# Kernel optimization log

Measured on AMD Instinct MI355X. Metric: run time of the kernel, lower is better.

Reference implementation:

```python
import jax, jax.numpy as jnp
from jax import lax

D_MODEL = 1024
BATCH = 2
SEQ = 16384
DEPTH = 4

GRID_W = 64
CTX_LEN = 256
N_MIXERS = 3
N_LRU = (DEPTH + 2) // 3
N_MLSTM = (DEPTH + 1) // 3
N_RWKV = DEPTH // 3

LRU_WIDTH = 1280
LRU_BLOCKS = 10
LRU_BS = LRU_WIDTH // LRU_BLOCKS
LRU_C = 8.0
CONV_W = 4

MLSTM_HEADS = 8
MLSTM_DK = 128
MLSTM_DV = 256
MLSTM_QK = MLSTM_HEADS * MLSTM_DK
MLSTM_WIDTH = MLSTM_HEADS * MLSTM_DV
MLSTM_CHUNK = 64

RWKV_HEAD = 64
RWKV_WIDTH = D_MODEL
RWKV_HEADS = RWKV_WIDTH // RWKV_HEAD
DECAY_RANK = 64
ICL_RANK = 64
GN_EPS = 64e-5
NORM_EPS = 1e-6


def rmsnorm(x, g):
    xf = x.astype(jnp.float32)
    y = xf * lax.rsqrt(jnp.mean(xf * xf, axis=-1, keepdims=True) + NORM_EPS)
    return (y * g.astype(jnp.float32)).astype(x.dtype)


def ada_params(cond, w, b):
    m = jax.nn.silu(cond) @ w + b
    return jnp.split(m, 3, axis=-1)


def centred_dwconv(u, w, b):
    k = w.shape[0]
    left = k // 2
    t = u.shape[1]
    up = jnp.pad(u, ((0, 0), (left, k - 1 - left), (0, 0)))
    out = b
    for j in range(k):
        out = out + up[:, j:j + t] * w[j]
    return out


def rglru_coeffs(u, gate_w, gate_b, lam):
    bsz, t, e = u.shape
    uf = u.astype(jnp.float32)
    ub = uf.reshape(bsz, t, LRU_BLOCKS, LRU_BS)
    gates = jnp.einsum('btnj,dgnjk->dgbtnk', ub, gate_w.astype(jnp.float32)).reshape(2, 2, bsz, t, e)
    gates = jax.nn.sigmoid(gates + gate_b[:, :, None, None, :].astype(jnp.float32))
    r, i = gates[:, 0], gates[:, 1]
    log_a = -LRU_C * jax.nn.softplus(-lam.astype(jnp.float32))[:, None, None, :] * r
    a = jnp.exp(log_a)
    b = jnp.sqrt(-jnp.expm1(2.0 * log_a)) * (i * uf[None])
    return a, b


def linear_scan(a, b, h0, reverse):
    def step(h, ab):
        h = ab[0] * h + ab[1]
        return h, h
    h_last, hs = lax.scan(step, h0, (jnp.moveaxis(a, 1, 0), jnp.moveaxis(b, 1, 0)), reverse=reverse)
    return jnp.moveaxis(hs, 0, 1), h_last


def rglru_bidir(a, b, h0):
    hf, lf = linear_scan(a[0], b[0], h0[0], False)
    hb, lb = linear_scan(a[1], b[1], h0[1], True)
    return hf + hb, jnp.stack([lf, lb])


def lru_mixer(hc, hx, w_in, conv_w, conv_b, gate_w, gate_b, lam, w_out, with_ctx):
    def coeffs(h):
        u, z = jnp.split(h @ w_in, 2, axis=-1)
        a, b = rglru_coeffs(centred_dwconv(u, conv_w, conv_b), gate_w, gate_b, lam)
        return a, b, z
    ac, bc, zc = coeffs(hc)
    h0 = jnp.zeros((2, hc.shape[0], LRU_WIDTH), jnp.float32)
    yc, state_c = rglru_bidir(ac, bc, h0)
    ax, bx, zx = coeffs(hx)
    yx, _ = rglru_bidir(ax, bx, state_c)
    out_x = (yx.astype(hx.dtype) * jax.nn.silu(zx)) @ w_out
    out_c = ((yc.astype(hc.dtype) * jax.nn.silu(zc)) @ w_out) if with_ctx else None
    return out_c, out_x


def mlstm_proj(h, w_in, gate_b):
    bsz, t, _ = h.shape
    splits = [MLSTM_QK, 2 * MLSTM_QK, 2 * MLSTM_QK + MLSTM_WIDTH, 2 * MLSTM_QK + 2 * MLSTM_WIDTH]
    q, k, v, z, g = jnp.split(h @ w_in, splits, axis=-1)
    heads = lambda y, d: y.reshape(bsz, t, MLSTM_HEADS, d).transpose(0, 2, 1, 3).astype(jnp.float32)
    q = heads(q, MLSTM_DK)
    k = heads(k, MLSTM_DK) * (MLSTM_DK ** -0.5)
    v = heads(v, MLSTM_DV)
    g = g.reshape(bsz, t, 2, 2, MLSTM_HEADS).astype(jnp.float32) + gate_b.astype(jnp.float32)
    g = g.transpose(2, 3, 0, 4, 1)
    log_i = g[:, 0]
    log_f = jax.nn.log_sigmoid(g[:, 1])
    return q, k, v, z, log_i, log_f


def mlstm_chunk_scan(q, k, v, log_i, log_f, state):
    bsz, nh, t, _ = q.shape
    L = MLSTM_CHUNK
    nc = t // L
    chunks = lambda y: jnp.moveaxis(y.reshape(bsz, nh, nc, L, *y.shape[3:]), 2, 0)
    causal = jnp.tril(jnp.ones((L, L), dtype=bool))

    def step(carry, inp):
        C, n, m = carry
        qc, kc, vc, ic, fc = inp
        bcum = jnp.cumsum(fc, axis=-1)
        logw = jnp.where(causal, bcum[..., :, None] - bcum[..., None, :] + ic[..., None, :], -jnp.inf)
        g = bcum + m[..., None]
        m_t = jnp.maximum(g, jnp.max(logw, axis=-1))
        s = jnp.einsum('bhtd,bhsd->bhts', qc, kc) * jnp.exp(logw - m_t[..., None])
        inter = jnp.exp(g - m_t)
        num = jnp.einsum('bhts,bhsv->bhtv', s, vc) + inter[..., None] * jnp.einsum('bhtd,bhdv->bhtv', qc, C)
        den = jnp.sum(s, axis=-1) + inter * jnp.einsum('bhtd,bhd->bht', qc, n)
        h = num / jnp.maximum(jnp.abs(den), jnp.exp(-m_t))[..., None]
        m_new = m_t[..., -1]
        wgt = jnp.exp(bcum[..., -1:] - bcum + ic - m_new[..., None])
        decay = jnp.exp(bcum[..., -1] + m - m_new)
        C = decay[..., None, None] * C + jnp.einsum('bhs,bhsd,bhsv->bhdv', wgt, kc, vc)
        n = decay[..., None] * n + jnp.einsum('bhs,bhsd->bhd', wgt, kc)
        return (C, n, m_new), h

    state, hs = lax.scan(step, state, (chunks(q), chunks(k), chunks(v), chunks(log_i), chunks(log_f)))
    return jnp.moveaxis(hs, 0, 2).reshape(bsz, nh, t, -1), state


def mlstm_bidir(q, k, v, log_i, log_f, states):
    flip = lambda y: jnp.flip(y, axis=2)
    hf, sf = mlstm_chunk_scan(q, k, v, log_i[0], log_f[0], states[0])
    hb, sb = mlstm_chunk_scan(flip(q), flip(k), flip(v), flip(log_i[1]), flip(log_f[1]), states[1])
    return hf + flip(hb), (sf, sb)


def mlstm_zero_state(bsz):
    return (jnp.zeros((bsz, MLSTM_HEADS, MLSTM_DK, MLSTM_DV), jnp.float32),
            jnp.zeros((bsz, MLSTM_HEADS, MLSTM_DK), jnp.float32),
            jnp.zeros((bsz, MLSTM_HEADS), jnp.float32))


def mlstm_mixer(hc, hx, w_in, gate_b, norm_g, w_out, with_ctx):
    def finish(hsum, z):
        bsz, _, t, _ = hsum.shape
        hn = hsum * lax.rsqrt(jnp.mean(hsum * hsum, axis=-1, keepdims=True) + NORM_EPS)
        hn = hn.transpose(0, 2, 1, 3).reshape(bsz, t, MLSTM_WIDTH) * norm_g
        return (hn.astype(z.dtype) * jax.nn.silu(z)) @ w_out
    qc, kc, vc, zc, ic, fc = mlstm_proj(hc, w_in, gate_b)
    zero = mlstm_zero_state(hc.shape[0])
    hcs, states_c = mlstm_bidir(qc, kc, vc, ic, fc, (zero, zero))
    qx, kx, vx, zx, ix, fx = mlstm_proj(hx, w_in, gate_b)
    hxs, _ = mlstm_bidir(qx, kx, vx, ix, fx, states_c)
    return (finish(hcs, zc) if with_ctx else None), finish(hxs, zx)


def shift_grid(h, rows):
    bsz, t, d = h.shape
    q = d // 4
    g = h.reshape(bsz, rows, GRID_W, d)
    left = jnp.pad(g[:, :, :-1, :q], ((0, 0), (0, 0), (1, 0), (0, 0)))
    right = jnp.pad(g[:, :, 1:, q:2 * q], ((0, 0), (0, 0), (0, 1), (0, 0)))
    up = jnp.pad(g[:, :-1, :, 2 * q:3 * q], ((0, 0), (1, 0), (0, 0), (0, 0)))
    down = jnp.pad(g[:, 1:, :, 3 * q:], ((0, 0), (0, 1), (0, 0), (0, 0)))
    return jnp.concatenate([left, right, up, down], axis=-1).reshape(bsz, t, d)


def shift_seq(h):
    half = h.shape[-1] // 2
    prev = jnp.pad(h[:, :-1, :half], ((0, 0), (1, 0), (0, 0)))
    nxt = jnp.pad(h[:, 1:, half:], ((0, 0), (0, 1), (0, 0)))
    return jnp.concatenate([prev, nxt], axis=-1)


def rwkv7_prep(h, shifted, mu, w_rkvz, w0, w1, w2, a0, a1, a2, k_k, k_a):
    hd = lambda y: y.reshape(*y.shape[:-1], RWKV_HEADS, RWKV_HEAD).astype(jnp.float32)
    xs = h[None] + (shifted - h)[None] * mu[:, None, None, :]
    r, k, v, z = jnp.einsum('gbtd,gde->gbte', xs[:4], w_rkvz)
    w_pre = w0[:, None, None, :] + jnp.einsum('xbtr,xre->xbte', jnp.tanh(jnp.einsum('btd,xdr->xbtr', xs[4], w1)), w2)
    decay = jnp.exp(-jnp.exp(-jax.nn.softplus(-w_pre.astype(jnp.float32)) - 0.5))
    a = jax.nn.sigmoid(a0[:, None, None, :] + jnp.einsum('xbtr,xre->xbte', jnp.einsum('btd,xdr->xbtr', xs[5], a1), a2))
    kk = hd(k * k_k)
    kk = kk / jnp.maximum(jnp.sqrt(jnp.sum(kk * kk, axis=-1, keepdims=True)), 1e-12)
    k_dir = k[None] * (1.0 + (a - 1.0) * k_a)
    return hd(r), hd(decay), kk, hd(a), hd(k_dir), hd(v), z


def rwkv7_scan(r, w, kk, a, k, v, s0, reverse):
    tm = lambda y: jnp.moveaxis(y, 1, 0)
    def step(s, inp):
        r_t, w_t, kk_t, a_t, k_t, v_t = inp
        s = (s * w_t[..., None, :]
             - jnp.einsum('bhvk,bhk->bhv', s, kk_t)[..., None] * (kk_t * a_t)[..., None, :]
             + v_t[..., :, None] * k_t[..., None, :])
        return s, jnp.einsum('bhvk,bhk->bhv', s, r_t)
    s_last, ys = lax.scan(step, s0, tuple(tm(y) for y in (r, w, kk, a, k, v)), reverse=reverse)
    return jnp.moveaxis(ys, 0, 1), s_last


def rwkv7_mixer(hc, hx, rows, mu, w_rkvz, w0, w1, w2, a0, a1, a2, k_k, k_a, r_k, ln_g, ln_b, w_out, with_ctx):
    def run(h, shifted, states):
        r, w, kk, a, k, v, z = rwkv7_prep(h, shifted, mu, w_rkvz, w0, w1, w2, a0, a1, a2, k_k, k_a)
        yf, sf = rwkv7_scan(r, w[0], kk, a[0], k[0], v, states[0], False)
        yb, sb = rwkv7_scan(r, w[1], kk, a[1], k[1], v, states[1], True)
        return (yf + yb, r, k, v, z), jnp.stack([sf, sb])

    def finish(y, r, k, v, z):
        mean = jnp.mean(y, axis=-1, keepdims=True)
        var = jnp.mean(jnp.square(y - mean), axis=-1, keepdims=True)
        y = ((y - mean) * lax.rsqrt(var + GN_EPS) * ln_g.reshape(RWKV_HEADS, RWKV_HEAD)
             + ln_b.reshape(RWKV_HEADS, RWKV_HEAD))
        bonus = jnp.sum(r[None] * k * r_k.reshape(RWKV_HEADS, RWKV_HEAD), axis=(0, -1))[..., None] * v
        y = (y + bonus).reshape(z.shape)
        return (y.astype(z.dtype) * jax.nn.silu(z)) @ w_out

    s0 = jnp.zeros((2, hc.shape[0], RWKV_HEADS, RWKV_HEAD, RWKV_HEAD), jnp.float32)
    parts_c, states_c = run(hc, shift_seq(hc), s0)
    parts_x, _ = run(hx, shift_grid(hx, rows), states_c)
    return (finish(*parts_c) if with_ctx else None), finish(*parts_x)


def setup_inputs(seed: int = 0) -> dict:
    key = jax.random.key(seed)
    ks = iter(jax.random.split(key, 40))
# ... rest of the reference not shown
```

## Files before the change

### kernel.hip

```cpp
#include <hip/hip_runtime.h>
#include <hip/hip_bf16.h>
#include <hip/hip_cooperative_groups.h>
#include <cstdio>
#include <cstring>
#include <type_traits>
namespace cg = cooperative_groups;

#ifndef DUP
#define DUP 0
#endif
#ifndef MEGA
#define MEGA 1
#endif

typedef unsigned short bfr;
using bf16x8 = __attribute__((ext_vector_type(8))) short;
using f32x4 = __attribute__((ext_vector_type(4))) float;

#define R_ 33280
#define BT_ 16640
#define NCH_ 260

#define OFF_XC 0ull
#define OFF_MOD 2097152ull
// ... 537 lines not shown
#pragma unroll
    for (int e = 0; e < 8; e++) acc[e] = cb[ch + e];
#pragma unroll
    for (int t = 0; t < 4; t++) { int oo = o + t - 2; if (oo < s0 || oo >= e0) continue;
      uint4 u = *(const uint4*)(U + (size_t)(row + t - 2) * 1280 + ch); const float* w = cw + t * 1280 + ch;
      acc[0] += w[0] * blo(u.x); acc[1] += w[1] * bhi(u.x); acc[2] += w[2] * blo(u.y); acc[3] += w[3] * bhi(u.y);
      acc[4] += w[4] * blo(u.z); acc[5] += w[5] * bhi(u.z); acc[6] += w[6] * blo(u.w); acc[7] += w[7] * bhi(u.w); }
    *(uint4*)(UC + (size_t)row * 1280 + ch) = uint4{pk2(acc[0], acc[1]), pk2(acc[2], acc[3]), pk2(acc[4], acc[5]), pk2(acc[6], acc[7])};
  }
}
__device__ __forceinline__ void ph_lru_s1(const P& p, int d) {
  const unsigned* AB = (const unsigned*)(p.ACT + A_AB); float2* AGG = (float2*)(p.ACT + A_AGG);
  const int t = ltid();
  for (int it = blockIdx.x * 8 + (t >> 6); it < 2600; it += gridDim.x * 8) {
    int b = it / 1300, r = it % 1300, cc = r / 5, ch = (r % 5) * 256 + (t & 63) * 4;
    float P0 = 1.f, Q0 = 0.f, P1 = 1.f, Q1 = 0.f, P2 = 1.f, Q2 = 0.f, P3 = 1.f, Q3 = 0.f;
#pragma unroll 8
    for (int q = 0; q < 64; q++) { uint4 u = *(const uint4*)(AB + (size_t)rowmap(d, b, cc * 64 + q) * 1280 + ch);
      float a0 = 1.f - bhi(u.x), a1 = 1.f - bhi(u.y), a2 = 1.f - bhi(u.z), a3 = 1.f - bhi(u.w);
      P0 *= a0; Q0 = a0 * Q0 + blo(u.x); P1 *= a1; Q1 = a1 * Q1 + blo(u.y); P2 *= a2; Q2 = a2 * Q2 + blo(u.z); P3 *= a3; Q3 = a3 * Q3 + blo(u.w); }
    float4* ag = (float4*)(AGG + (size_t)(b * NCH_ + cc) * 1280 + ch); ag[0] = float4{P0, Q0, P1, Q1}; ag[1] = float4{P2, Q2, P3, Q3};
  }
}
__device__ __forceinline__ void ph_lru_s2(const P& p) {
  const float2* AGG = (const float2*)(p.ACT + A_AGG); float* CAR = (float*)(p.ACT + A_CAR);
  for (int it = blockIdx.x; it < 5; it += gridDim.x) {
    int idx = it * 512 + ltid(), b = idx / 1280, ch = idx % 1280; float h = 0.f;
#pragma unroll 20
    for (int cc = 0; cc < NCH_; cc++) { size_t o = (size_t)(b * NCH_ + cc) * 1280 + ch; float2 a = AGG[o]; CAR[o] = h; h = a.x * h + a.y; }
  }
}
__device__ __forceinline__ void ph_lru_s3(const P& p, int d) {
  const unsigned* AB = (const unsigned*)(p.ACT + A_AB); const float* CAR = (const float*)(p.ACT + A_CAR);
  bfr* HF = (bfr*)(p.ACT + A_HF); bfr* Z = (bfr*)(p.ACT + A_Z);
  const int t = ltid();
  for (int it = blockIdx.x * 8 + (t >> 6); it < 2600; it += gridDim.x * 8) {
    int b = it / 1300, r = it % 1300, cc = r / 5, ch = (r % 5) * 256 + (t & 63) * 4;
    float4 h = *(const float4*)(CAR + (size_t)(b * NCH_ + cc) * 1280 + ch);
#pragma unroll 8
    for (int q = 0; q < 64; q++) { size_t o = (size_t)rowmap(d, b, cc * 64 + q) * 1280 + ch; uint4 u = *(const uint4*)(AB + o);
      h.x = (1.f - bhi(u.x)) * h.x + blo(u.x); h.y = (1.f - bhi(u.y)) * h.y + blo(u.y); h.z = (1.f - bhi(u.z)) * h.z + blo(u.z); h.w = (1.f - bhi(u.w)) * h.w + blo(u.w);
      if (d == 0) *(uint2*)(HF + o) = uint2{pk2(h.x, h.y), pk2(h.z, h.w)};
      else { uint2 hf = *(const uint2*)(HF + o), zz = *(const uint2*)(Z + o);
        *(uint2*)(Z + o) = uint2{pk2((blo(hf.x) + h.x) * siluf(blo(zz.x)), (bhi(hf.x) + h.y) * siluf(bhi(zz.x))), pk2((blo(hf.y) + h.z) * siluf(blo(zz.y)), (bhi(hf.y) + h.w) * siluf(bhi(zz.y)))}; } }
  }
}
__device__ __forceinline__ void ph_ml_stat(const P& p) {
  const bfr* HS = (const bfr*)(p.ACT + A_HS); float* RS = (float*)(p.ACT + A_RSTD);
  const int lane = ltid() & 63, wid = ltid() >> 6;
  for (int it = blockIdx.x; it < 4160; it += gridDim.x) {
    int row = it * 8 + wid; const bfr* hp = HS + (size_t)row * 2048 + lane * 32; float ss = 0.f;
#pragma unroll
// ... 26 lines not shown
    s += __shfl_xor(s, 1); s += __shfl_xor(s, 2); float mean = s * (1.f / 64.f);
    float q = 0.f;
#pragma unroll
    for (int e = 0; e < 16; e++) { float dlt = y[e] - mean; q += dlt * dlt; }
    q += __shfl_xor(q, 1); q += __shfl_xor(q, 2); float rs = rsqrtf(q * (1.f / 64.f) + 64e-5f);
    float bon = BON[(size_t)row * 16 + hd] + BON[(size_t)(R_ + row) * 16 + hd];
    float o[16];
#pragma unroll
    for (int e = 0; e < 16; e++) { float yn = (y[e] - mean) * rs * lg[ch + e] + lb[ch + e]; o[e] = (yn + bon * v[e]) * siluf(z[e]); }
#pragma unroll
    for (int i = 0; i < 2; i++)
      *(uint4*)(Y + (size_t)row * 1024 + ch + i * 8) = uint4{pk2(o[i * 8], o[i * 8 + 1]), pk2(o[i * 8 + 2], o[i * 8 + 3]), pk2(o[i * 8 + 4], o[i * 8 + 5]), pk2(o[i * 8 + 6], o[i * 8 + 7])};
  }
}

#define QS 136
#define VS 72
#define MLG_BYTES 45056
__device__ __forceinline__ void ph_ml_scan(const P& p, int j, char* smem0) {
  const int d = ltid() >> 8;
  char* smem = smem0 + d * MLG_BYTES;
  bfr* sQ = (bfr*)smem; bfr* sK = sQ + 64 * QS; bfr* sVT = sK + 64 * QS; bfr* sCT = sVT + 16 * VS;
  float* sN = (float*)(sCT + 16 * QS);
  float* sEs = sN + 128; float* sCt = sEs + 64; float* sBc = sCt + 64; float* sWg = sBc + 64; float* sNr = sWg + 64;
  const bfr* QKV = (const bfr*)(p.ACT + A_QKV); const float* GT = (const float*)(p.ACT + A_GATE); bfr* HS = (bfr*)(p.ACT + A_HS);
  const float* gbias = p.ml_gate_b + (size_t)j * 32;
  const int tid = ltid() & 255, lane = tid & 63, w = tid >> 6, l15 = lane & 15, q4 = lane >> 4;
  for (int it = blockIdx.x; it < 256; it += gridDim.x) {
    const int b = it >> 7, hh = (it >> 4) & 7, sl = it & 15;
    f32x4 Cacc[2];
    Cacc[0] = f32x4{0.f, 0.f, 0.f, 0.f}; Cacc[1] = f32x4{0.f, 0.f, 0.f, 0.f};
    float mcur = 0.f;
    for (int i = tid; i < 16 * QS; i += 256) sCT[i] = 0;
    if (tid < 128) sN[tid] = 0.f;
    uint4 pq0, pq1, pq2, pq3, pk0, pk1, pk2, pk3, pv = uint4{0u, 0u, 0u, 0u}; float pgi, pgf;
#define ML_ROW0(s_) (d == 0 ? b * BT_ + 64 * (s_) : rowmap(1, b, 64 * (s_) + 63))
#define ML_LD(i_, PQ, PK) { int idx = tid + 256 * (i_), rho = idx >> 4, c8 = idx & 15; const bfr* src = QKV + (size_t)(r0n + rho) * 4096 + hh * 128 + c8 * 8; PQ = *(const uint4*)src; PK = *(const uint4*)(src + 1024); }
#define ML_ISSUE(s_) { const int r0n = ML_ROW0(s_); ML_LD(0, pq0, pk0) ML_LD(1, pq1, pk1) ML_LD(2, pq2, pk2) ML_LD(3, pq3, pk3) \
      if (tid < 128) pv = *(const uint4*)(QKV + (size_t)(r0n + (tid >> 1)) * 4096 + 2048 + hh * 256 + sl * 16 + (tid & 1) * 8); \
      { const float* gp_ = GT + (size_t)(r0n + (d ? 63 - lane : lane)) * 32 + d * 16 + hh; pgi = gp_[0]; pgf = gp_[8]; } }
#define ML_ST(i_, PQ, PK) { int idx = tid + 256 * (i_), rho = idx >> 4, c8 = idx & 15; *(uint4*)(sQ + rho * QS + c8 * 8) = PQ; *(uint4*)(sK + rho * QS + c8 * 8) = PK; }
#define ML_COMMIT() { ML_ST(0, pq0, pk0) ML_ST(1, pq1, pk1) ML_ST(2, pq2, pk2) ML_ST(3, pq3, pk3) \
      if (tid < 128) { int rho = tid >> 1, vb = (tid & 1) * 8; \
        sVT[(vb + 0) * VS + rho] = (bfr)(pv.x & 0xffff); sVT[(vb + 1) * VS + rho] = (bfr)(pv.x >> 16); \
        sVT[(vb + 2) * VS + rho] = (bfr)(pv.y & 0xffff); sVT[(vb + 3) * VS + rho] = (bfr)(pv.y >> 16); \
        sVT[(vb + 4) * VS + rho] = (bfr)(pv.z & 0xffff); sVT[(vb + 5) * VS + rho] = (bfr)(pv.z >> 16); \
        sVT[(vb + 6) * VS + rho] = (bfr)(pv.w & 0xffff); sVT[(vb + 7) * VS + rho] = (bfr)(pv.w >> 16); } }
    ML_ISSUE(0)
    __syncthreads();
    for (int s = 0; s < NCH_; s++) {
      const int r0 = ML_ROW0(s);
      ML_COMMIT()
      float mxl, decay;
      {
        int rho = d ? 63 - lane : lane;
        float gi = pgi + gbias[(d * 2 + 0) * 8 + hh], gf = pgf + gbias[(d * 2 + 1) * 8 + hh];
        float fc = fminf(gf, 0.f) - __logf(1.f + __expf(-fabsf(gf)));
// ... 24 lines not shown
      for (int a = 0; a < 4; a++) { sacc[a] = f32x4{0.f, 0.f, 0.f, 0.f};
#pragma unroll
        for (int ks = 0; ks < 4; ks++) { bf16x8 kf = *(const bf16x8*)(sK + (16 * a + l15) * QS + ks * 32 + q4 * 8); sacc[a] = __builtin_amdgcn_mfma_f32_16x16x32_bf16(kf, qf[ks], sacc[a], 0, 0, 0); } }
      const float ctt = sCt[rt]; const float ect = __expf(ctt); float densum = 0.f;
#pragma unroll
      for (int a = 0; a < 4; a++) { const float4 ex4 = *(const float4*)(sEs + 16 * a + 4 * q4); const float exv[4] = {ex4.x, ex4.y, ex4.z, ex4.w};
#pragma unroll
        for (int jj = 0; jj < 4; jj++) { int rs_ = 16 * a + 4 * q4 + jj; bool valid = d == 0 ? rs_ <= rt : rs_ >= rt;
          float wv = valid ? ect * exv[jj] : 0.f; float sv = sacc[a][jj] * wv; sacc[a][jj] = sv; densum += sv; } }
      densum += __shfl_xor(densum, 16); densum += __shfl_xor(densum, 32);
      bf16x8 sf[2], vf[2];
#pragma unroll
      for (int ks = 0; ks < 2; ks++) {
#pragma unroll
        for (int jj = 0; jj < 4; jj++) { sf[ks][jj] = (short)f2b(sacc[2 * ks][jj]); sf[ks][4 + jj] = (short)f2b(sacc[2 * ks + 1][jj]); }
        uint2 v0 = *(const uint2*)(sVT + l15 * VS + 32 * ks + 4 * q4), v1 = *(const uint2*)(sVT + l15 * VS + 32 * ks + 16 + 4 * q4);
        uint4 vv = uint4{v0.x, v0.y, v1.x, v1.y}; vf[ks] = *(bf16x8*)&vv;
      }
      f32x4 num = f32x4{0.f, 0.f, 0.f, 0.f}, numC = f32x4{0.f, 0.f, 0.f, 0.f};
#pragma unroll
      for (int ks = 0; ks < 2; ks++) num = __builtin_amdgcn_mfma_f32_16x16x32_bf16(vf[ks], sf[ks], num, 0, 0, 0);
#pragma unroll
      for (int ks = 0; ks < 4; ks++) { bf16x8 cf = *(const bf16x8*)(sCT + l15 * QS + ks * 32 + q4 * 8); numC = __builtin_amdgcn_mfma_f32_16x16x32_bf16(cf, qf[ks], numC, 0, 0, 0); }
      float qn = 0.f;
#pragma unroll
      for (int i = 0; i < 4; i++) { uint4 u = *(const uint4*)(sQ + rt * QS + 32 * q4 + i * 8); const float* nn = sN + 32 * q4 + i * 8;
        qn += blo(u.x) * nn[0] + bhi(u.x) * nn[1] + blo(u.y) * nn[2] + bhi(u.y) * nn[3] + blo(u.z) * nn[4] + bhi(u.z) * nn[5] + blo(u.w) * nn[6] + bhi(u.w) * nn[7]; }
      qn += __shfl_xor(qn, 16); qn += __shfl_xor(qn, 32);
      {
        float inter = __expf(mold + ctt); float den = densum + inter * qn; float dn = fmaxf(fabsf(den), __expf(ctt - sBc[rt])); float inv = __builtin_amdgcn_rcpf(dn);
        f32x4 hv;
#pragma unroll
        for (int jj = 0; jj < 4; jj++) hv[jj] = (num[jj] + inter * numC[jj]) * inv;
        if (!first) { unsigned ux = (unsigned)uu, uy = (unsigned)(uu >> 32);
          hv[0] += blo(ux); hv[1] += bhi(ux); hv[2] += blo(uy); hv[3] += bhi(uy); }
        store4b(hp, hv);
      }
      __syncthreads();
      {
        bf16x8 vw[2], wa[2];
#pragma unroll
        for (int ks = 0; ks < 2; ks++)
#pragma unroll
          for (int e = 0; e < 8; e++) { int rs_ = 32 * ks + (e < 4 ? 4 * q4 + e : 16 + 4 * q4 + e - 4); const float wg_ = sWg[rs_]; vw[ks][e] = (short)f2b(b2f((bfr)vf[ks][e]) * wg_); wa[ks][e] = l15 == 0 ? (short)f2b(wg_) : (short)0; }
#pragma unroll
        for (int a = 0; a < 2; a++) {
          int dk = 32 * w + 16 * a + l15;
#pragma unroll
          for (int jj = 0; jj < 4; jj++) Cacc[a][jj] *= decay;
          f32x4 nacc = f32x4{0.f, 0.f, 0.f, 0.f};
#pragma unroll
          for (int ks = 0; ks < 2; ks++) { bf16x8 kt;
#pragma unroll
            for (int e = 0; e < 8; e++) { int rs_ = 32 * ks + (e < 4 ? 4 * q4 + e : 16 + 4 * q4 + e - 4); kt[e] = (short)sK[rs_ * QS + dk]; }
            Cacc[a] = __builtin_amdgcn_mfma_f32_16x16x32_bf16(vw[ks], kt, Cacc[a], 0, 0, 0);
            nacc = __builtin_amdgcn_mfma_f32_16x16x32_bf16(wa[ks], kt, nacc, 0, 0, 0); }
          if (q4 == 0) sNr[dk] = nacc[0];
#pragma unroll
          for (int jj = 0; jj < 4; jj++) sCT[(4 * q4 + jj) * QS + dk] = f2b(Cacc[a][jj]);
        }
      }
      __syncthreads();
      if (tid < 128) sN[tid] = decay * sN[tid] + sNr[tid];
    }
    __syncthreads();
  }
}

#define CS 72
#define CSLOT(i_) ((bfr*)smem + (i_) * (64 * CS))
#define A_SST (A_R7B + 362086400ull)
__device__ __forceinline__ f32x4 cmm(const bfr* X, const bfr* YT, int ti, int tj, int l15, int q4) {
  f32x4 acc = f32x4{0.f, 0.f, 0.f, 0.f};
#pragma unroll
  for (int ks = 0; ks < 2; ks++) { bf16x8 a = *(const bf16x8*)(X + (16 * ti + l15) * CS + 32 * ks + 8 * q4); bf16x8 b = *(const bf16x8*)(YT + (16 * tj + l15) * CS + 32 * ks + 8 * q4);
    acc = __builtin_amdgcn_mfma_f32_16x16x32_bf16(a, b, acc, 0, 0, 0); }
  return acc;
}
template <int MODE> __device__ __forceinline__ f32x4 cmm_mask(const bfr* X, const bfr* YT, int ti, int tj, int l15, int q4) {
  f32x4 acc = f32x4{0.f, 0.f, 0.f, 0.f};
#pragma unroll
  for (int ks = 0; ks < 2; ks++) { const int kb = 2 * ks + (q4 >> 1);
    const bool ok = MODE == 1 ? ((kb == 0 && tj == 1) || (kb == 2 && tj == 3)) : (kb < 2 && tj >= 2);
    bf16x8 a = *(const bf16x8*)(X + (16 * ti + l15) * CS + 32 * ks + 8 * q4); bf16x8 bz = bf16x8{0, 0, 0, 0, 0, 0, 0, 0};
    if (ok) bz = *(const bf16x8*)(YT + (16 * tj + l15) * CS + 32 * ks + 8 * q4);
    acc = __builtin_amdgcn_mfma_f32_16x16x32_bf16(a, bz, acc, 0, 0, 0); }
  return acc;
}
__device__ __forceinline__ void st_row(bfr* dst, int r0, int c, f32x4 v) {
#pragma unroll
  for (int jj = 0; jj < 4; jj++) dst[(r0 + jj) * CS + c] = f2b(v[jj]); }
__device__ __forceinline__ void st_tr(bfr* dst, int r0, int c, f32x4 v) { store4b(dst + c * CS + r0, v); }
__device__ __forceinline__ f32x4 ld_row(const bfr* src, int r0, int c) { f32x4 v;
#pragma unroll
  for (int jj = 0; jj < 4; jj++) v[jj] = b2f(src[(r0 + jj) * CS + c]);
  return v; }
__device__ __forceinline__ f32x4 ld_tr(const bfr* src, int r0, int c) { uint2 u = *(const uint2*)(src + c * CS + r0); return f32x4{blo(u.x), bhi(u.x), blo(u.y), bhi(u.y)}; }

__device__ __forceinline__ void ph_r7_ca(const P& p, int j, int win, char* smem) {
  float* LW = (float*)(smem + 7 * 9216); float* AT = (float*)(smem + 9 * 9216); float* WL = (float*)(smem + 14 * 9216);
  const bfr* RK = (const bfr*)(p.ACT + A_RKVZ); const bfr* WMb = (const bfr*)(p.ACT + A_WM); const bfr* AMb = (const bfr*)(p.ACT + A_AM);
  float* BON = (float*)(p.ACT + A_BON); bfr* WB = p.H;
  const float* kkp = p.r7_k_k + (size_t)j * 1024; const float* kap = p.r7_k_a + (size_t)j * 1024; const float* rkp = p.r7_r_k + (size_t)j * 1024;
  const int tid = ltid(), lane = tid & 63, w = tid >> 6, l15 = lane & 15, q4 = lane >> 4, ti = w >> 1, tj0 = (w & 1) * 2;
  const int c0 = win * 26;
  for (int it = blockIdx.x; it < 1664; it += gridDim.x) {
    const int chain = it / 26, cl = it - chain * 26, c = c0 + cl, d = chain & 1, b = chain >> 5, h = (chain >> 1) & 15;
    {
      const int rowA = rowmap(d, b, 64 * c + 16 * ti + l15);
      const float* w0 = p.r7_w0 + (size_t)(j * 2 + d) * 1024 + h * 64; const float* a0 = p.r7_a0 + (size_t)(j * 2 + d) * 1024 + h * 64;
#pragma unroll
      for (int tt = 0; tt < 2; tt++) { const int tj = tj0 + tt; f32x4 aw = f32x4{0.f, 0.f, 0.f, 0.f}, aa = aw;
#pragma unroll
        for (int ks = 0; ks < 2; ks++) {
          bf16x8 xw = *(const bf16x8*)(WMb + (size_t)rowA * 128 + d * 64 + 32 * ks + 8 * q4), xa = *(const bf16x8*)(AMb + (size_t)rowA * 128 + d * 64 + 32 * ks + 8 * q4);
          bf16x8 yw = *(const bf16x8*)(p.W + WR_UP + d * 65536 + (size_t)(h * 64 + 16 * tj + l15) * 64 + 32 * ks + 8 * q4);
          bf16x8 ya = *(const bf16x8*)(p.W + WR_UP + (2 + d) * 65536 + (size_t)(h * 64 + 16 * tj + l15) * 64 + 32 * ks + 8 * q4);
          aw = __builtin_amdgcn_mfma_f32_16x16x32_bf16(xw, yw, aw, 0, 0, 0); aa = __builtin_amdgcn_mfma_f32_16x16x32_bf16(xa, ya, aa, 0, 0, 0); }
        const int ch = 16 * tj + l15; const float w0v = w0[ch], a0v = a0[ch];
#pragma unroll
        for (int jj = 0; jj < 4; jj++) { const int tau = 16 * ti + 4 * q4 + jj; LW[tau * 64 + ch] = -0.6065306597126334f * sigm(w0v + aw[jj]); AT[tau * 64 + ch] = sigm(a0v + aa[jj]); }
      }
    }
    __syncthreads();
    if (tid < 64) { float acc = 0.f;
#pragma unroll 8
      for (int t = 0; t < 64; t++) { acc += LW[t * 64 + tid]; LW[t * 64 + tid] = acc; } }
    __syncthreads();
    {
      const int tau = tid >> 3, sc = tid & 7, col = h * 64 + sc * 8; const int row = rowmap(d, b, 64 * c + tau);
// ... 67 lines not shown
      for (int tt = 0; tt < 2; tt++) { const int tj = tj0 + tt, r0 = 16 * ti + 4 * q4, cc = 16 * tj + l15; st_row(CSLOT(13), r0, cc, cmm_mask<1>(CSLOT(2), CSLOT(8), ti, tj, l15, q4)); }
      __syncthreads();
#pragma unroll
      for (int tt = 0; tt < 2; tt++) { const int tj = tj0 + tt, r0 = 16 * ti + 4 * q4, cc = 16 * tj + l15;
        f32x4 v = ld_row(CSLOT(2), r0, cc) - cmm(CSLOT(13), CSLOT(12), ti, tj, l15, q4); st_row(CSLOT(0), r0, cc, v); st_tr(CSLOT(1), r0, cc, v); }
      __syncthreads();
#pragma unroll
      for (int tt = 0; tt < 2; tt++) { const int tj = tj0 + tt, r0 = 16 * ti + 4 * q4, cc = 16 * tj + l15; st_row(CSLOT(13), r0, cc, cmm_mask<2>(CSLOT(0), CSLOT(8), ti, tj, l15, q4)); }
      __syncthreads();
#pragma unroll
      for (int tt = 0; tt < 2; tt++) { const int tj = tj0 + tt, r0 = 16 * ti + 4 * q4, cc = 16 * tj + l15;
        f32x4 v = ld_row(CSLOT(0), r0, cc) - cmm(CSLOT(13), CSLOT(1), ti, tj, l15, q4);
#pragma unroll
        for (int jj = 0; jj < 4; jj++) if (r0 + jj == cc) v[jj] -= 1.f;
        st_row(CSLOT(2), r0, cc, v); }
      __syncthreads();
    }
#pragma unroll
    for (int tt = 0; tt < 2; tt++) { const int tj = tj0 + tt, r0 = 16 * ti + 4 * q4, cc = 16 * tj + l15;
      f32x4 g = cmm(CSLOT(10), CSLOT(2), ti, tj, l15, q4) + ld_row(CSLOT(10), r0, cc); st_row(CSLOT(12), r0, cc, g);
      f32x4 hh = cmm(CSLOT(5), CSLOT(2), ti, tj, l15, q4) + ld_row(CSLOT(5), r0, cc); st_row(CSLOT(13), r0, cc, hh); }
    __syncthreads();
    {
      bfr* out = WB + (size_t)(chain * 26 + cl) * 16384;
#pragma unroll
      for (int tt = 0; tt < 2; tt++) { const int tj = tj0 + tt, r0 = 16 * ti + 4 * q4, cc = 16 * tj + l15;
        f32x4 v = ld_tr(CSLOT(3), r0, cc) - cmm(CSLOT(4), CSLOT(12), ti, tj, l15, q4);
        store4b(out + cc * 64 + r0, v);
        v = ld_tr(CSLOT(11), r0, cc) - cmm(CSLOT(9), CSLOT(12), ti, tj, l15, q4);
        store4b(out + 4096 + cc * 64 + r0, v);
        v = -cmm(CSLOT(4), CSLOT(13), ti, tj, l15, q4);
#pragma unroll
        for (int jj = 0; jj < 4; jj++) if (r0 + jj == cc) v[jj] += WL[cc];
        store4b(out + 8192 + cc * 64 + r0, v);
        v = ld_tr(CSLOT(6), r0, cc) - cmm(CSLOT(9), CSLOT(13), ti, tj, l15, q4);
        store4b(out + 12288 + cc * 64 + r0, v);
      }
    }
    __syncthreads();
  }
}

__device__ __forceinline__ void ph_r7_cb(const P& p, int win, char* smem) {
  bfr* Sh = (bfr*)smem; bfr* Sl = Sh + 2 * 16 * CS; bfr* VT = Sl + 2 * 16 * CS;
  const bfr* WB = p.H; const bfr* RK = (const bfr*)(p.ACT + A_RKVZ); bfr* SST = (bfr*)(p.ACT + A_SST);
  const int tid = ltid(), lane = tid & 63, w = tid >> 6, l15 = lane & 15, q4 = lane >> 4;
  const int c0 = win * 26;
  for (int it = blockIdx.x; it < 256; it += gridDim.x) {
    const int d = it & 1, b = it >> 7, h = (it >> 3) & 15, rg = (it >> 1) & 3, chain = (b * 16 + h) * 2 + d;
    bfr* Y = d ? R7_Y2 : (bfr*)(p.ACT + A_Y);
    bfr* sst = SST + (size_t)(chain * 4 + rg) * 2048;
    __syncthreads();
    if (tid < 256) { const int hl = tid >> 7, e = tid & 127, rr = e >> 3, c8 = e & 7; uint4 v = uint4{0u, 0u, 0u, 0u};
      if (win > 0) v = *(const uint4*)(sst + hl * 1024 + rr * 64 + c8 * 8);
      *(uint4*)((hl ? Sl : Sh) + rr * CS + c8 * 8) = v; }
    const int vtau = tid >> 3, vp = tid & 7;
    { const int row = rowmap(d, b, 64 * c0 + vtau); unsigned vv = *(const unsigned*)(RK + (size_t)row * 4096 + 2048 + h * 64 + rg * 16 + 2 * vp);
      VT[(2 * vp) * CS + vtau] = (bfr)(vv & 0xffff); VT[(2 * vp + 1) * CS + vtau] = (bfr)(vv >> 16); }
    const bfr* bbase = WB + (size_t)(chain * 26) * 16384 + (w < 4 ? 8192 + (16 * w + l15) * 64 : (16 * (w - 4) + l15) * 64) + 8 * q4;
    bf16x8 rb1[4][2], rb2[4][2]; unsigned rv[4];
#define CB_LOAD(u_, s_) { const int ss_ = (s_) < 26 ? (s_) : 25; const bfr* bp_ = bbase + (size_t)ss_ * 16384; \
      rb1[u_][0] = *(const bf16x8*)bp_; rb1[u_][1] = *(const bf16x8*)(bp_ + 32); rb2[u_][0] = *(const bf16x8*)(bp_ + 4096); rb2[u_][1] = *(const bf16x8*)(bp_ + 4096 + 32); \
      const int sv_ = ss_ + 1 < 26 ? ss_ + 1 : 25; const int rowv_ = rowmap(d, b, 64 * (c0 + sv_) + vtau); \
      rv[u_] = *(const unsigned*)(RK + (size_t)rowv_ * 4096 + 2048 + h * 64 + rg * 16 + 2 * vp); }
    CB_LOAD(0, 0) CB_LOAD(1, 1) CB_LOAD(2, 2) CB_LOAD(3, 3)
    __syncthreads();
    for (int g = 0; g < 7; g++) {
#pragma unroll
      for (int u = 0; u < 4; u++) {
        const int s = 4 * g + u;
        if (s < 26) {
          const int cur = s & 1, nxt = cur ^ 1, c = c0 + s;
          bf16x8 sh[2], sl[2], vt[2];
#pragma unroll
          for (int ks = 0; ks < 2; ks++) { sh[ks] = *(const bf16x8*)(Sh + (cur * 16 + l15) * CS + 32 * ks + 8 * q4); sl[ks] = *(const bf16x8*)(Sl + (cur * 16 + l15) * CS + 32 * ks + 8 * q4);
            vt[ks] = *(const bf16x8*)(VT + (cur * 16 + l15) * CS + 32 * ks + 8 * q4); }
          f32x4 a1 = f32x4{0.f, 0.f, 0.f, 0.f}, a2 = a1;
#pragma unroll
          for (int ks = 0; ks < 2; ks++) { a1 = __builtin_amdgcn_mfma_f32_16x16x32_bf16(sh[ks], rb1[u][ks], a1, 0, 0, 0); a2 = __builtin_amdgcn_mfma_f32_16x16x32_bf16(vt[ks], rb2[u][ks], a2, 0, 0, 0); }
#pragma unroll
          for (int ks = 0; ks < 2; ks++) a1 = __builtin_amdgcn_mfma_f32_16x16x32_bf16(sl[ks], rb1[u][ks], a1, 0, 0, 0);
          a1 = a1 + a2;
          if (w < 4) {
#pragma unroll
            for (int jj = 0; jj < 4; jj++) { const bfr hi = f2b(a1[jj]); Sh[(nxt * 16 + 4 * q4 + jj) * CS + 16 * w + l15] = hi; Sl[(nxt * 16 + 4 * q4 + jj) * CS + 16 * w + l15] = f2b(a1[jj] - b2f(hi)); }
          } else {
            const int rowy = rowmap(d, b, 64 * c + 16 * (w - 4) + l15);
            store4b(Y + (size_t)rowy * 1024 + h * 64 + rg * 16 + 4 * q4, a1);
          }
          if (s + 1 < 26) { VT[(nxt * 16 + 2 * vp) * CS + vtau] = (bfr)(rv[u] & 0xffff); VT[(nxt * 16 + 2 * vp + 1) * CS + vtau] = (bfr)(rv[u] >> 16); }
          if (s + 4 < 26) CB_LOAD(u, s + 4)
          __syncthreads();
        }
      }
    }
    if (tid < 256) { const int hl = tid >> 7, e = tid & 127, rr = e >> 3, c8 = e & 7; *(uint4*)(sst + hl * 1024 + rr * 64 + c8 * 8) = *(const uint4*)((hl ? Sl : Sh) + rr * CS + c8 * 8); }
  }
}

__device__ __forceinline__ void run_phase(const P& p, int ph, int layer, int d, char* smem) {
  Ctx c; c.layer = layer; c.j = layer / 3; c.d = d; c.wc = layer < 3 ? 1 : 0;
  switch (ph) {
    case PH_PRE: ph_pre(p, smem); break;
    case PH_NORM: ph_norm(p, layer, smem); break;
    case PH_LRU_IN: big_gemm(smem, p.H, p.W, 2560, 1024, F_LruIn{p.ACT}); break;
    case PH_LRU_CONV: ph_lru_conv(p, c.j); break;
    case PH_LRU_GATE: gemm_phase<G_LruGate>(p, c, smem); break;
    case PH_LRU_S1: ph_lru_s1(p, d); break;
    case PH_LRU_S2: ph_lru_s2(p); break;
    case PH_LRU_S3: ph_lru_s3(p, d); break;
    case PH_LRU_OUT: big_gemm(smem, (const bfr*)(p.ACT + A_Z), p.W + WL_OUT, 1024, 1280, F_Resid{p.Xx, p.Xc, p.MOD + (size_t)layer * 3 * 3072, c.wc}); break;
    case PH_ML_IN: big_gemm(smem, p.H, p.W, 4352, 1024, F_MlIn{p.ACT}); break;
    case PH_ML_SCAN: ph_ml_scan(p, c.j, smem); break;
    case PH_ML_STAT: ph_ml_stat(p); break;
    case PH_ML_Z: big_gemm(smem, p.H, p.W + WM_Z, 2048, 1024, F_MlZ{p.ACT, p.ml_norm_g + (size_t)c.j * 2048}); break;
    case PH_ML_OUT: big_gemm(smem, (const bfr*)(p.ACT + A_HS), p.W + WM_OUT, 1024, 2048, F_Resid{p.Xx, p.Xc, p.MOD + (size_t)layer * 3 * 3072, c.wc}); break;
    case PH_R7_IN: big_gemm(smem, p.H, p.W, 4352, 2048, F_R7In{p.ACT}); break;
    case PH_R7_SHIFT: ph_r7_shift(p); break;
    case PH_R7_CA: ph_r7_ca(p, c.j, d, smem); break;
    case PH_R7_CB: ph_r7_cb(p, d, smem); break;
    case PH_R7_FIN: ph_r7_fin(p, c.j); break;
    case PH_R7_OUT: big_gemm(smem, (const bfr*)(p.ACT + A_Y), p.W + WR_OUT, 1024, 1024, F_Resid{p.Xx, p.Xc, p.MOD + (size_t)layer * 3 * 3072, c.wc}); break;
    case PH_FINAL: ph_final(p); break;
  }
}


#define XB_TMO      128
#define XB_XCNT(j)  (256  + 64 * (j))
#define XB_XSUB(j)  (1280 + 64 * (j))
#define XB_XGEN(j)  (2304 + 64 * (j))
#define XB_TOP      3328
// ... 73 lines not shown
    if (si + 1 < p.nsched) { if (si == 0) grid.sync(); else xcd_barrier(xb); }
  }
}
#endif

extern "C" void kernel_launch(void* const* d_in, const int* in_sizes, int n_in, void* d_out, int out_size, void* d_ws, size_t ws_size, hipStream_t stream) {
  P p; memset(&p, 0, sizeof(p));
  const float** f = (const float**)&p;
  for (int i = 0; i < 33; i++) f[i] = (const float*)d_in[i];
  char* ws = (char*)d_ws;
  p.Xx = (float*)d_out; p.Xc = (float*)(ws + OFF_XC); p.MOD = (float*)(ws + OFF_MOD); p.W = (bfr*)(ws + OFF_W); p.H = (bfr*)(ws + OFF_H); p.ACT = ws + OFF_ACT; p.bar = (unsigned*)(ws + OFF_BAR); p.CL = (float*)(ws + OFF_CL);
  int n = 0;
  auto add = [&](int ph, int layer, int d) { p.sched[n * 3] = ph; p.sched[n * 3 + 1] = layer; p.sched[n * 3 + 2] = d; n++; };
  add(PH_PRE, 0, 0);
  if (DUP & 4) add(PH_PRE, 0, 0);
  for (int l = 0; l < 4; l++) {
    add(PH_NORM, l, 0); if (DUP & 4) add(PH_NORM, l, 0);
    int kind = l % 3;
    const bool dg = DUP & 1, ds = DUP & 2;
    if (kind == 0) { add(PH_LRU_IN, l, 0); if (dg) add(PH_LRU_IN, l, 0); add(PH_LRU_CONV, l, 0); if (DUP & 4) add(PH_LRU_CONV, l, 0);
      for (int d = 0; d < 2; d++) { add(PH_LRU_GATE, l, d); if (dg) add(PH_LRU_GATE, l, d); add(PH_LRU_S1, l, d); if (DUP & 8) add(PH_LRU_S1, l, d); add(PH_LRU_S2, l, d); if (DUP & 16) add(PH_LRU_S2, l, d); add(PH_LRU_S3, l, d); }
      add(PH_LRU_OUT, l, 0); }
    else if (kind == 1) { add(PH_ML_IN, l, 0); if (dg) add(PH_ML_IN, l, 0); add(PH_ML_SCAN, l, 0); if (ds) add(PH_ML_SCAN, l, 0); add(PH_ML_STAT, l, 0); if (DUP & 4) add(PH_ML_STAT, l, 0); add(PH_ML_Z, l, 0); add(PH_ML_OUT, l, 0); }
    else { add(PH_R7_SHIFT, l, 0); add(PH_R7_IN, l, 0); if (dg) add(PH_R7_IN, l, 0); for (int wi = 0; wi < 10; wi++) { add(PH_R7_CA, l, wi); if (DUP & 32) add(PH_R7_CA, l, wi); add(PH_R7_CB, l, wi); } add(PH_R7_FIN, l, 0); add(PH_R7_OUT, l, 0); }
  }
  add(PH_FINAL, 0, 0);
  p.nsched = n;
  if (ws_size < WS_NEED) fprintf(stderr, "workspace too small: %zu < %llu\n", ws_size, (unsigned long long)WS_NEED);
#if MEGA
  static int grid_blocks = 0;
  if (!grid_blocks) { int dev = 0, cus = 0, per = 0; hipGetDevice(&dev); hipDeviceGetAttribute(&cus, hipDeviceAttributeMultiprocessorCount, dev);
    hipFuncSetAttribute((const void*)mega_kernel, hipFuncAttributeMaxDynamicSharedMemorySize, SMEM_BYTES);
    hipOccupancyMaxActiveBlocksPerMultiprocessor(&per, mega_kernel, 512, SMEM_BYTES); if (per > 1) per = 1; if (per < 1) per = 1; grid_blocks = cus * per; }
  hipMemsetAsync(ws + OFF_BAR, 0, XCD_BAR_WORDS * 4, stream);
  void* args[] = {&p};
  hipError_t e = hipLaunchCooperativeKernel((void*)mega_kernel, dim3(grid_blocks), dim3(512), args, SMEM_BYTES, stream);
  if (e != hipSuccess) fprintf(stderr, "cooperative launch failed: %s (grid %d)\n", hipGetErrorString(e), grid_blocks);
#else
  static int once = 0; if (!once) { once = 1; hipFuncSetAttribute((const void*)phase_kernel, hipFuncAttributeMaxDynamicSharedMemorySize, SMEM_BYTES); }
  for (int si = 0; si < n; si++) phase_kernel<<<256, 512, SMEM_BYTES, stream>>>(p, si);
#endif
}
```

Measured before the change: 8.149 ms.

## Parallelise LRU carry scan, use MFMA for mLSTM normaliser, retile RWKV windows

The LRU stage-2 carry scan now splits the 260 chunks into 8 segments per block with a two-level scan through shared memory. Previously only 5 blocks each ran a serial 260-step chain. The mLSTM scan replaces a per-lane dot product plus shuffles for q·n with an MFMA against a bf16 copy of the normaliser kept in shared memory, which lowers its precision. The RWKV chunk windows change from 10 windows of 26 chunks to 13 windows of 20. This adds more grid-wide phases in exchange for smaller per-phase work.

```diff
diff --git a/kernel.hip b/kernel.hip
--- a/kernel.hip
+++ b/kernel.hip
@@ -583,12 +583,22 @@
     float4* ag = (float4*)(AGG + (size_t)(b * NCH_ + cc) * 1280 + ch); ag[0] = float4{P0, Q0, P1, Q1}; ag[1] = float4{P2, Q2, P3, Q3};
   }
 }
-__device__ __forceinline__ void ph_lru_s2(const P& p) {
+__device__ __forceinline__ void ph_lru_s2(const P& p, char* smem) {
   const float2* AGG = (const float2*)(p.ACT + A_AGG); float* CAR = (float*)(p.ACT + A_CAR);
-  for (int it = blockIdx.x; it < 5; it += gridDim.x) {
-    int idx = it * 512 + ltid(), b = idx / 1280, ch = idx % 1280; float h = 0.f;
-#pragma unroll 20
-    for (int cc = 0; cc < NCH_; cc++) { size_t o = (size_t)(b * NCH_ + cc) * 1280 + ch; float2 a = AGG[o]; CAR[o] = h; h = a.x * h + a.y; }
+  float* sP = (float*)smem; float* sQ = sP + 512;
+  const int tid = ltid(), chl = tid & 63, seg = tid >> 6;
+  for (int it = blockIdx.x; it < 40; it += gridDim.x) {
+    const int b = it / 20, ch = (it % 20) * 64 + chl; const int cb = seg * 33, ce = cb + 33 < NCH_ ? cb + 33 : NCH_;
+    float Pp = 1.f, Q = 0.f;
+#pragma unroll 11
+    for (int cc = cb; cc < ce; cc++) { float2 a = AGG[(size_t)(b * NCH_ + cc) * 1280 + ch]; Pp *= a.x; Q = a.x * Q + a.y; }
+    __syncthreads();
+    sP[seg * 64 + chl] = Pp; sQ[seg * 64 + chl] = Q;
+    __syncthreads();
+    float h = 0.f;
+    for (int s2 = 0; s2 < seg; s2++) h = sP[s2 * 64 + chl] * h + sQ[s2 * 64 + chl];
+#pragma unroll 11
+    for (int cc = cb; cc < ce; cc++) { size_t o = (size_t)(b * NCH_ + cc) * 1280 + ch; float2 a = AGG[o]; CAR[o] = h; h = a.x * h + a.y; }
   }
 }
 __device__ __forceinline__ void ph_lru_s3(const P& p, int d) {
@@ -661,7 +671,7 @@
   char* smem = smem0 + d * MLG_BYTES;
   bfr* sQ = (bfr*)smem; bfr* sK = sQ + 64 * QS; bfr* sVT = sK + 64 * QS; bfr* sCT = sVT + 16 * VS;
   float* sN = (float*)(sCT + 16 * QS);
-  float* sEs = sN + 128; float* sCt = sEs + 64; float* sBc = sCt + 64; float* sWg = sBc + 64; float* sNr = sWg + 64;
+  float* sEs = sN + 128; float* sCt = sEs + 64; float* sBc = sCt + 64; float* sWg = sBc + 64; float* sNr = sWg + 64; bfr* sNb = (bfr*)(sNr + 256);
   const bfr* QKV = (const bfr*)(p.ACT + A_QKV); const float* GT = (const float*)(p.ACT + A_GATE); bfr* HS = (bfr*)(p.ACT + A_HS);
   const float* gbias = p.ml_gate_b + (size_t)j * 32;
   const int tid = ltid() & 255, lane = tid & 63, w = tid >> 6, l15 = lane & 15, q4 = lane >> 4;
@@ -671,7 +681,7 @@
     Cacc[0] = f32x4{0.f, 0.f, 0.f, 0.f}; Cacc[1] = f32x4{0.f, 0.f, 0.f, 0.f};
     float mcur = 0.f;
     for (int i = tid; i < 16 * QS; i += 256) sCT[i] = 0;
-    if (tid < 128) sN[tid] = 0.f;
+    if (tid < 128) { sN[tid] = 0.f; sNb[tid] = 0; }
     uint4 pq0, pq1, pq2, pq3, pk0, pk1, pk2, pk3, pv = uint4{0u, 0u, 0u, 0u}; float pgi, pgf;
 #define ML_ROW0(s_) (d == 0 ? b * BT_ + 64 * (s_) : rowmap(1, b, 64 * (s_) + 63))
 #define ML_LD(i_, PQ, PK) { int idx = tid + 256 * (i_), rho = idx >> 4, c8 = idx & 15; const bfr* src = QKV + (size_t)(r0n + rho) * 4096 + hh * 128 + c8 * 8; PQ = *(const uint4*)src; PK = *(const uint4*)(src + 1024); }
@@ -742,11 +752,11 @@
       for (int ks = 0; ks < 2; ks++) num = __builtin_amdgcn_mfma_f32_16x16x32_bf16(vf[ks], sf[ks], num, 0, 0, 0);
 #pragma unroll
       for (int ks = 0; ks < 4; ks++) { bf16x8 cf = *(const bf16x8*)(sCT + l15 * QS + ks * 32 + q4 * 8); numC = __builtin_amdgcn_mfma_f32_16x16x32_bf16(cf, qf[ks], numC, 0, 0, 0); }
-      float qn = 0.f;
-#pragma unroll
-      for (int i = 0; i < 4; i++) { uint4 u = *(const uint4*)(sQ + rt * QS + 32 * q4 + i * 8); const float* nn = sN + 32 * q4 + i * 8;
-        qn += blo(u.x) * nn[0] + bhi(u.x) * nn[1] + blo(u.y) * nn[2] + bhi(u.y) * nn[3] + blo(u.z) * nn[4] + bhi(u.z) * nn[5] + blo(u.w) * nn[6] + bhi(u.w) * nn[7]; }
-      qn += __shfl_xor(qn, 16); qn += __shfl_xor(qn, 32);
+      f32x4 qnacc = f32x4{0.f, 0.f, 0.f, 0.f};
+#pragma unroll
+      for (int ks = 0; ks < 4; ks++) { bf16x8 na = bf16x8{0, 0, 0, 0, 0, 0, 0, 0}; if (l15 == 0) na = *(const bf16x8*)(sNb + ks * 32 + q4 * 8);
+        qnacc = __builtin_amdgcn_mfma_f32_16x16x32_bf16(na, qf[ks], qnacc, 0, 0, 0); }
+      const float qn = __shfl(qnacc[0], l15);
       {
         float inter = __expf(mold + ctt); float den = densum + inter * qn; float dn = fmaxf(fabsf(den), __expf(ctt - sBc[rt])); float inv = __builtin_amdgcn_rcpf(dn);
         f32x4 hv;
@@ -781,7 +791,7 @@
         }
       }
       __syncthreads();
-      if (tid < 128) sN[tid] = decay * sN[tid] + sNr[tid];
+      if (tid < 128) { const float nv = decay * sN[tid] + sNr[tid]; sN[tid] = nv; sNb[tid] = f2b(nv); }
     }
     __syncthreads();
   }
@@ -823,9 +833,9 @@
   float* BON = (float*)(p.ACT + A_BON); bfr* WB = p.H;
   const float* kkp = p.r7_k_k + (size_t)j * 1024; const float* kap = p.r7_k_a + (size_t)j * 1024; const float* rkp = p.r7_r_k + (size_t)j * 1024;
   const int tid = ltid(), lane = tid & 63, w = tid >> 6, l15 = lane & 15, q4 = lane >> 4, ti = w >> 1, tj0 = (w & 1) * 2;
-  const int c0 = win * 26;
-  for (int it = blockIdx.x; it < 1664; it += gridDim.x) {
-    const int chain = it / 26, cl = it - chain * 26, c = c0 + cl, d = chain & 1, b = chain >> 5, h = (chain >> 1) & 15;
+  const int c0 = win * 20;
+  for (int it = blockIdx.x; it < 1280; it += gridDim.x) {
+    const int chain = it / 20, cl = it - chain * 20, c = c0 + cl, d = chain & 1, b = chain >> 5, h = (chain >> 1) & 15;
     {
       const int rowA = rowmap(d, b, 64 * c + 16 * ti + l15);
       const float* w0 = p.r7_w0 + (size_t)(j * 2 + d) * 1024 + h * 64; const float* a0 = p.r7_a0 + (size_t)(j * 2 + d) * 1024 + h * 64;
@@ -939,7 +949,7 @@
       f32x4 hh = cmm(CSLOT(5), CSLOT(2), ti, tj, l15, q4) + ld_row(CSLOT(5), r0, cc); st_row(CSLOT(13), r0, cc, hh); }
     __syncthreads();
     {
-      bfr* out = WB + (size_t)(chain * 26 + cl) * 16384;
+      bfr* out = WB + (size_t)(chain * 20 + cl) * 16384;
 #pragma unroll
       for (int tt = 0; tt < 2; tt++) { const int tj = tj0 + tt, r0 = 16 * ti + 4 * q4, cc = 16 * tj + l15;
         f32x4 v = ld_tr(CSLOT(3), r0, cc) - cmm(CSLOT(4), CSLOT(12), ti, tj, l15, q4);
@@ -962,7 +972,7 @@
   bfr* Sh = (bfr*)smem; bfr* Sl = Sh + 2 * 16 * CS; bfr* VT = Sl + 2 * 16 * CS;
   const bfr* WB = p.H; const bfr* RK = (const bfr*)(p.ACT + A_RKVZ); bfr* SST = (bfr*)(p.ACT + A_SST);
   const int tid = ltid(), lane = tid & 63, w = tid >> 6, l15 = lane & 15, q4 = lane >> 4;
-  const int c0 = win * 26;
+  const int c0 = win * 20;
   for (int it = blockIdx.x; it < 256; it += gridDim.x) {
     const int d = it & 1, b = it >> 7, h = (it >> 3) & 15, rg = (it >> 1) & 3, chain = (b * 16 + h) * 2 + d;
     bfr* Y = d ? R7_Y2 : (bfr*)(p.ACT + A_Y);
@@ -974,19 +984,19 @@
     const int vtau = tid >> 3, vp = tid & 7;
     { const int row = rowmap(d, b, 64 * c0 + vtau); unsigned vv = *(const unsigned*)(RK + (size_t)row * 4096 + 2048 + h * 64 + rg * 16 + 2 * vp);
       VT[(2 * vp) * CS + vtau] = (bfr)(vv & 0xffff); VT[(2 * vp + 1) * CS + vtau] = (bfr)(vv >> 16); }
-    const bfr* bbase = WB + (size_t)(chain * 26) * 16384 + (w < 4 ? 8192 + (16 * w + l15) * 64 : (16 * (w - 4) + l15) * 64) + 8 * q4;
+    const bfr* bbase = WB + (size_t)(chain * 20) * 16384 + (w < 4 ? 8192 + (16 * w + l15) * 64 : (16 * (w - 4) + l15) * 64) + 8 * q4;
     bf16x8 rb1[4][2], rb2[4][2]; unsigned rv[4];
-#define CB_LOAD(u_, s_) { const int ss_ = (s_) < 26 ? (s_) : 25; const bfr* bp_ = bbase + (size_t)ss_ * 16384; \
+#define CB_LOAD(u_, s_) { const int ss_ = (s_) < 20 ? (s_) : 19; const bfr* bp_ = bbase + (size_t)ss_ * 16384; \
       rb1[u_][0] = *(const bf16x8*)bp_; rb1[u_][1] = *(const bf16x8*)(bp_ + 32); rb2[u_][0] = *(const bf16x8*)(bp_ + 4096); rb2[u_][1] = *(const bf16x8*)(bp_ + 4096 + 32); \
-      const int sv_ = ss_ + 1 < 26 ? ss_ + 1 : 25; const int rowv_ = rowmap(d, b, 64 * (c0 + sv_) + vtau); \
+      const int sv_ = ss_ + 1 < 20 ? ss_ + 1 : 19; const int rowv_ = rowmap(d, b, 64 * (c0 + sv_) + vtau); \
       rv[u_] = *(const unsigned*)(RK + (size_t)rowv_ * 4096 + 2048 + h * 64 + rg * 16 + 2 * vp); }
     CB_LOAD(0, 0) CB_LOAD(1, 1) CB_LOAD(2, 2) CB_LOAD(3, 3)
     __syncthreads();
-    for (int g = 0; g < 7; g++) {
+    for (int g = 0; g < 5; g++) {
 #pragma unroll
       for (int u = 0; u < 4; u++) {
         const int s = 4 * g + u;
-        if (s < 26) {
+        if (s < 20) {
           const int cur = s & 1, nxt = cur ^ 1, c = c0 + s;
           bf16x8 sh[2], sl[2], vt[2];
 #pragma unroll
@@ -1005,8 +1015,8 @@
             const int rowy = rowmap(d, b, 64 * c + 16 * (w - 4) + l15);
             store4b(Y + (size_t)rowy * 1024 + h * 64 + rg * 16 + 4 * q4, a1);
           }
-          if (s + 1 < 26) { VT[(nxt * 16 + 2 * vp) * CS + vtau] = (bfr)(rv[u] & 0xffff); VT[(nxt * 16 + 2 * vp + 1) * CS + vtau] = (bfr)(rv[u] >> 16); }
-          if (s + 4 < 26) CB_LOAD(u, s + 4)
+          if (s + 1 < 20) { VT[(nxt * 16 + 2 * vp) * CS + vtau] = (bfr)(rv[u] & 0xffff); VT[(nxt * 16 + 2 * vp + 1) * CS + vtau] = (bfr)(rv[u] >> 16); }
+          if (s + 4 < 20) CB_LOAD(u, s + 4)
           __syncthreads();
         }
       }
@@ -1024,7 +1034,7 @@
     case PH_LRU_CONV: ph_lru_conv(p, c.j); break;
     case PH_LRU_GATE: gemm_phase<G_LruGate>(p, c, smem); break;
     case PH_LRU_S1: ph_lru_s1(p, d); break;
-    case PH_LRU_S2: ph_lru_s2(p); break;
+    case PH_LRU_S2: ph_lru_s2(p, smem); break;
     case PH_LRU_S3: ph_lru_s3(p, d); break;
     case PH_LRU_OUT: big_gemm(smem, (const bfr*)(p.ACT + A_Z), p.W + WL_OUT, 1024, 1280, F_Resid{p.Xx, p.Xc, p.MOD + (size_t)layer * 3 * 3072, c.wc}); break;
     case PH_ML_IN: big_gemm(smem, p.H, p.W, 4352, 1024, F_MlIn{p.ACT}); break;
@@ -1144,7 +1154,7 @@
       for (int d = 0; d < 2; d++) { add(PH_LRU_GATE, l, d); if (dg) add(PH_LRU_GATE, l, d); add(PH_LRU_S1, l, d); if (DUP & 8) add(PH_LRU_S1, l, d); add(PH_LRU_S2, l, d); if (DUP & 16) add(PH_LRU_S2, l, d); add(PH_LRU_S3, l, d); }
       add(PH_LRU_OUT, l, 0); }
     else if (kind == 1) { add(PH_ML_IN, l, 0); if (dg) add(PH_ML_IN, l, 0); add(PH_ML_SCAN, l, 0); if (ds) add(PH_ML_SCAN, l, 0); add(PH_ML_STAT, l, 0); if (DUP & 4) add(PH_ML_STAT, l, 0); add(PH_ML_Z, l, 0); add(PH_ML_OUT, l, 0); }
-    else { add(PH_R7_SHIFT, l, 0); add(PH_R7_IN, l, 0); if (dg) add(PH_R7_IN, l, 0); for (int wi = 0; wi < 10; wi++) { add(PH_R7_CA, l, wi); if (DUP & 32) add(PH_R7_CA, l, wi); add(PH_R7_CB, l, wi); } add(PH_R7_FIN, l, 0); add(PH_R7_OUT, l, 0); }
+    else { add(PH_R7_SHIFT, l, 0); add(PH_R7_IN, l, 0); if (dg) add(PH_R7_IN, l, 0); for (int wi = 0; wi < 13; wi++) { add(PH_R7_CA, l, wi); if (DUP & 32) add(PH_R7_CA, l, wi); add(PH_R7_CB, l, wi); } add(PH_R7_FIN, l, 0); add(PH_R7_OUT, l, 0); }
   }
   add(PH_FINAL, 0, 0);
   p.nsched = n;
```

After: 7.853 ms. 3.6% less time.
